# Kernel optimization log

Measured on AMD Instinct MI355X. Metric: run time of the kernel, lower is better.

The kernel has to match this reference:

```python
"""Hybrid streaming-encoder residual block (DEPTH layers) with two parallel linear-attention mixers.

Per layer:
  h = RMSNorm(x)
  one combined input projection of h -> Gated DeltaNet q/k/v/z/beta/a | GLA q/k/v/r/low-rank gate | two branch gates
  branch A: Gated DeltaNet (short causal conv + SiLU on q/k/v, L2-normed q/k, per-head decay, chunked delta rule)
  branch B: GLA (low-rank data-dependent per-key-channel decay, chunked)
  m = sigmoid(gA) * (oA @ P_A) + sigmoid(gB) * (oB @ P_B);  x = x + m @ W_out
  x = x + ConvGLU(RMSNorm(x))  (gate path passes a width-3 causal depthwise conv before SiLU)
Final RMSNorm.

Inputs: x (BATCH, SEQ, D_MODEL) float32 plus per-layer parameters stacked on a leading DEPTH axis.
Output: (BATCH, SEQ, D_MODEL).
"""
import math
import jax, jax.numpy as jnp
from jax import lax
import numpy as np

D_MODEL = 4096
BATCH = 4
SEQ = 2048
DEPTH = 1

CHUNK = 64
DN_HEADS = 16
DN_DK = 128
DN_DV = 128
DN_CONV = 4
DN_KEY = DN_HEADS * DN_DK
DN_VAL = DN_HEADS * DN_DV
DN_QKV = 2 * DN_KEY + DN_VAL
GLA_HEADS = 8
GLA_DK = 128
GLA_DV = 256
GLA_KEY = GLA_HEADS * GLA_DK
GLA_VAL = GLA_HEADS * GLA_DV
GLA_RANK = 16
GLA_TAU = 16
GLA_BLOCK = 16
D_FF = 11008
FFN_CONV = 3
EPS = 1e-6
IN_SIZES = (DN_QKV, DN_VAL, DN_HEADS, DN_HEADS, GLA_KEY, GLA_KEY, GLA_VAL, GLA_VAL, GLA_RANK, D_MODEL, D_MODEL)
IN_COLS = DN_QKV + DN_VAL + 2 * DN_HEADS + 2 * GLA_KEY + 2 * GLA_VAL + GLA_RANK + 2 * D_MODEL


def rms_norm(x, w):
    xf = x.astype(jnp.float32)
    y = xf * lax.rsqrt(jnp.mean(xf * xf, axis=-1, keepdims=True) + EPS)
    return (y * w.astype(jnp.float32)).astype(x.dtype)


def gated_rms_norm(o, w, z):
    of = o.astype(jnp.float32)
    y = of * lax.rsqrt(jnp.mean(of * of, axis=-1, keepdims=True) + EPS)
    return y * w.astype(jnp.float32) * jax.nn.silu(z.astype(jnp.float32))


def l2_norm(x):
    return x * lax.rsqrt(jnp.sum(x * x, axis=-1, keepdims=True) + EPS)


def causal_dwconv(x, w):
    K = w.shape[0]
    T = x.shape[1]
    xp = jnp.pad(x, ((0, 0), (K - 1, 0), (0, 0)))
    y = xp[:, 0:T, :] * w[0]
    for i in range(1, K):
        y = y + xp[:, i:i + T, :] * w[i]
    return y


def gated_deltanet_chunked(q, k, v, beta, g):
    Bsz, T, H, dk = q.shape
    dv = v.shape[-1]
    N = T // CHUNK

    def chunks(t):
        return t.reshape(Bsz, N, CHUNK, H, t.shape[-1]).transpose(1, 0, 3, 2, 4)

    q = chunks(q) * (DN_DK ** -0.5)
    k = chunks(k)
    v = chunks(v)
    beta = chunks(beta[..., None])[..., 0]
    g = chunks(g[..., None])[..., 0]
    b = jnp.cumsum(g, axis=-1)
    tril = jnp.tril(jnp.ones((CHUNK, CHUNK), bool))
    decay = jnp.exp(jnp.where(tril, b[..., :, None] - b[..., None, :], -jnp.inf))
    k_beta = k * beta[..., None]
    a = jnp.einsum('nbhid,nbhjd->nbhij', k_beta, k) * decay
    eye = jnp.broadcast_to(jnp.eye(CHUNK, dtype=jnp.float32), a.shape)
    t_inv = lax.linalg.triangular_solve(a, eye, left_side=True, lower=True, unit_diagonal=True)
    w = t_inv @ (k_beta * jnp.exp(b)[..., None])
    u = t_inv @ (v * beta[..., None])
    att = jnp.einsum('nbhid,nbhjd->nbhij', q, k) * decay

    def step(S, c):
        qc, kc, uc, wc, attc, bc = c
        v_new = uc - wc @ S
        o = (qc * jnp.exp(bc)[..., None]) @ S + attc @ v_new
        b_last = bc[..., -1:]
        S = jnp.exp(b_last)[..., None] * S + jnp.einsum('bhcd,bhce->bhde', kc * jnp.exp(b_last - bc)[..., None], v_new)
        return S, o

    S0 = jnp.zeros((Bsz, H, dk, dv), jnp.float32)
    _, o = lax.scan(step, S0, (q, k, u, w, att, b))
    return o.transpose(1, 0, 3, 2, 4).reshape(Bsz, T, H, dv)


def gla_chunked(q, k, v, gk):
    Bsz, T, H, dk = q.shape
    dv = v.shape[-1]
    N = T // GLA_BLOCK

    def blocks(t):
        return t.reshape(Bsz, N, GLA_BLOCK, H, t.shape[-1]).transpose(1, 0, 3, 2, 4)

    causal = jnp.tril(jnp.ones((GLA_BLOCK, GLA_BLOCK), bool))[:, :, None]

    def step(S, blk):
        qb, kb, vb, gb = blk
        b = jnp.cumsum(gb, axis=2)
        diff = jnp.where(causal, b[:, :, :, None, :] - b[:, :, None, :, :], -jnp.inf)
        att = jnp.sum(qb[:, :, :, None, :] * kb[:, :, None, :, :] * jnp.exp(diff), axis=-1)
        o = jnp.einsum('bhid,bhde->bhie', qb * jnp.exp(b), S) + jnp.einsum('bhij,bhje->bhie', att, vb)
        b_last = b[:, :, -1:, :]
        S = jnp.exp(b_last[:, :, 0, :, None]) * S + jnp.einsum('bhjd,bhje->bhde', kb * jnp.exp(b_last - b), vb)
        return S, o

    S0 = jnp.zeros((Bsz, H, dk, dv), jnp.float32)
    _, o = lax.scan(step, S0, (blocks(q * (GLA_DK ** -0.5)), blocks(k), blocks(v), blocks(gk)))
    return o.transpose(1, 0, 3, 2, 4).reshape(Bsz, T, H, dv)


def mixer_sublayer(x, norm_w, w_in, dn_conv_w, dn_a_log, dn_dt_bias, dn_norm_w,
                   gla_w_alpha2, gla_b_alpha, gla_norm_w, w_branch_dn, w_branch_gla, w_out):
    Bsz, T, _ = x.shape
    f32 = jnp.float32
    h = rms_norm(x, norm_w)
    proj = h @ w_in
    split_at = list(np.cumsum(IN_SIZES)[:-1])
    (dn_qkv, dn_z, dn_b, dn_a, gl_q, gl_k, gl_v, gl_r, gl_lr, gate_dn, gate_gla) = jnp.split(proj, split_at, axis=-1)

    qkv = jax.nn.silu(causal_dwconv(dn_qkv, dn_conv_w)).astype(f32)
    dq, dk, dv = jnp.split(qkv, [DN_KEY, 2 * DN_KEY], axis=-1)
    dq = l2_norm(dq.reshape(Bsz, T, DN_HEADS, DN_DK))
    dk = l2_norm(dk.reshape(Bsz, T, DN_HEADS, DN_DK))
    dv = dv.reshape(Bsz, T, DN_HEADS, DN_DV)
    beta = jax.nn.sigmoid(dn_b.astype(f32))
    g = -jnp.exp(dn_a_log.astype(f32)) * jax.nn.softplus(dn_a.astype(f32) + dn_dt_bias.astype(f32))
    o_dn = gated_deltanet_chunked(dq, dk, dv, beta, g)
    o_dn = gated_rms_norm(o_dn, dn_norm_w, dn_z.reshape(Bsz, T, DN_HEADS, DN_DV))
    o_dn = o_dn.reshape(Bsz, T, DN_VAL).astype(x.dtype)

    gq = gl_q.astype(f32).reshape(Bsz, T, GLA_HEADS, GLA_DK)
    gk_ = gl_k.astype(f32).reshape(Bsz, T, GLA_HEADS, GLA_DK)
    gv = gl_v.astype(f32).reshape(Bsz, T, GLA_HEADS, GLA_DV)
    log_alpha = jax.nn.log_sigmoid((gl_lr @ gla_w_alpha2 + gla_b_alpha).astype(f32)) / GLA_TAU
    log_alpha = log_alpha.reshape(Bsz, T, GLA_HEADS, GLA_DK)
    o_gla = gla_chunked(gq, gk_, gv, log_alpha)
    o_gla = gated_rms_norm(o_gla, gla_norm_w, gl_r.reshape(Bsz, T, GLA_HEADS, GLA_DV))
    o_gla = o_gla.reshape(Bsz, T, GLA_VAL).astype(x.dtype)

    merged = jax.nn.sigmoid(gate_dn) * (o_dn @ w_branch_dn) + jax.nn.sigmoid(gate_gla) * (o_gla @ w_branch_gla)
    return x + merged @ w_out


def ffn_sublayer(x, norm_w, w_ffn_in, ffn_conv_w, ffn_conv_b, w_ffn_out):
    h = rms_norm(x, norm_w)
    gate, up = jnp.split(h @ w_ffn_in, 2, axis=-1)
    gate = causal_dwconv(gate, ffn_conv_w) + ffn_conv_b
    return x + (jax.nn.silu(gate) * up) @ w_ffn_out


def setup_inputs(seed: int = 0) -> dict:
    key = jax.random.key(seed)
    ks = jax.random.split(key, 20)
    f32 = jnp.float32
    L = DEPTH

    def nrm(k, shape, scale):
        return jax.random.normal(k, shape, f32) * scale

    x = jax.random.normal(ks[0], (BATCH, SEQ, D_MODEL), f32)
    norm_mix_w = 1.0 + nrm(ks[1], (L, D_MODEL), 0.01)
    w_in = nrm(ks[2], (L, D_MODEL, IN_COLS), D_MODEL ** -0.5)
    dn_conv_w = nrm(ks[3], (L, DN_CONV, DN_QKV), DN_CONV ** -0.5)
    dn_a_log = jnp.log(jax.random.uniform(ks[4], (L, DN_HEADS), f32, 1.0, 16.0))
    dt = jnp.exp(jax.random.uniform(ks[5], (L, DN_HEADS), f32, math.log(1e-3), math.log(1e-1)))
    dn_dt_bias = dt + jnp.log(-jnp.expm1(-dt))
    dn_norm_w = 1.0 + nrm(ks[6], (L, DN_DV), 0.01)
    gla_w_alpha2 = nrm(ks[7], (L, GLA_RANK, GLA_KEY), GLA_RANK ** -0.5)
    gla_b_alpha = nrm(ks[8], (L, GLA_KEY), 0.01)
    gla_norm_w = 1.0 + nrm(ks[9], (L, GLA_DV), 0.01)
    w_branch_dn = nrm(ks[10], (L, DN_VAL, D_MODEL), DN_VAL ** -0.5)
    w_branch_gla = nrm(ks[11], (L, GLA_VAL, D_MODEL), GLA_VAL ** -0.5)
    w_out = nrm(ks[12], (L, D_MODEL, D_MODEL), D_MODEL ** -0.5)
    norm_ffn_w = 1.0 + nrm(ks[13], (L, D_MODEL), 0.01)
    w_ffn_in = nrm(ks[14], (L, D_MODEL, 2 * D_FF), D_MODEL ** -0.5)
    ffn_conv_w = nrm(ks[15], (L, FFN_CONV, D_FF), FFN_CONV ** -0.5)
    ffn_conv_b = nrm(ks[16], (L, D_FF), 0.01)
    w_ffn_out = nrm(ks[17], (L, D_FF, D_MODEL), D_FF ** -0.5)
    norm_final_w = 1.0 + nrm(ks[18], (D_MODEL,), 0.01)
    return {'x': x, 'norm_mix_w': norm_mix_w, 'w_in': w_in, 'dn_conv_w': dn_conv_w,
            'dn_a_log': dn_a_log, 'dn_dt_bias': dn_dt_bias, 'dn_norm_w': dn_norm_w,
            'gla_w_alpha2': gla_w_alpha2, 'gla_b_alpha': gla_b_alpha, 'gla_norm_w': gla_norm_w,
            'w_branch_dn': w_branch_dn, 'w_branch_gla': w_branch_gla, 'w_out': w_out,
            'norm_ffn_w': norm_ffn_w, 'w_ffn_in': w_ffn_in, 'ffn_conv_w': ffn_conv_w,
            'ffn_conv_b': ffn_conv_b, 'w_ffn_out': w_ffn_out, 'norm_final_w': norm_final_w}


def reference(x, norm_mix_w, w_in, dn_conv_w, dn_a_log, dn_dt_bias, dn_norm_w,
              gla_w_alpha2, gla_b_alpha, gla_norm_w, w_branch_dn, w_branch_gla, w_out,
              norm_ffn_w, w_ffn_in, ffn_conv_w, ffn_conv_b, w_ffn_out, norm_final_w):
    for l in range(DEPTH):
        x = mixer_sublayer(x, norm_mix_w[l], w_in[l], dn_conv_w[l], dn_a_log[l], dn_dt_bias[l], dn_norm_w[l],
                           gla_w_alpha2[l], gla_b_alpha[l], gla_norm_w[l], w_branch_dn[l], w_branch_gla[l], w_out[l])
        x = ffn_sublayer(x, norm_ffn_w[l], w_ffn_in[l], ffn_conv_w[l], ffn_conv_b[l], w_ffn_out[l])
    return rms_norm(x, norm_final_w)
```

## Files before the change

kernel.hip:

```cpp
#define MK_ONE_LAUNCH 1
#include <hip/hip_runtime.h>
#include <cstdio>
#include <cstdint>
namespace pg8 {
#define PG8_LAS __attribute__((address_space(3)))
typedef unsigned short bf16_t;
typedef short bf16x8 __attribute__((ext_vector_type(8)));
typedef float f32x4 __attribute__((ext_vector_type(4)));
typedef unsigned u32x4 __attribute__((ext_vector_type(4)));
constexpr int BM = 256, BK = 64, HALF = 128, HTB = HALF * BK * 2  , STAGE_BYTES = 8 * HTB, NXCD = 8, WGM = 8;

__host__ __device__ __forceinline__ int lds_byte(int r, int c) { const int st = (r >> 4) * 2 + (c >> 5), rr = r & 15, cc = c & 31, ob = rr * 64 + cc * 2; return st * 1024 + (ob ^ (((ob >> 9) & 1) << 5)); }
__host__ __device__ __forceinline__ void stage_rc(int b, int& R, int& C) { const int st = b / 1024, sb = b % 1024, swz = sb ^ (((sb >> 9) & 1) << 5); R = (st >> 1) * 16 + swz / 64; C = (st & 1) * 32 + (swz % 64) / 2; }
__host__ __device__ __forceinline__ int perm32(int rho) { const int n = rho >> 4, i = rho & 15; return 8 * (i >> 2) + 4 * n + (i & 3); }

struct Unit { int pm, pn; };
struct Gemm { const bf16_t* A; const bf16_t* Bt; int M, N, K; };

struct StaticOrder {
    int nM, nN, nwg, G, c;
    __host__ __device__ void init(int M, int N, int G_, int c_) { nM = M / BM; nN = N / BM; nwg = nM * nN; G = G_; c = c_; }
    __host__ __device__ bool next(int i, Unit& u) const {
        const long L = (long)i * G + c; if (L >= nwg) return false;
        int wgid = (int)L; { const int q = nwg / NXCD, r = nwg % NXCD, xcd = wgid % NXCD, off = wgid / NXCD; wgid = (xcd < r ? xcd * (q + 1) : r * (q + 1) + (xcd - r) * q) + off; }
        const int nig = WGM * nN, gid = wgid / nig, fm = gid * WGM, gsz = (nM - fm) < WGM ? (nM - fm) : WGM;
        u.pm = fm + ((wgid % nig) % gsz); u.pn = (wgid % nig) / gsz; return true;
    }
    __device__ __forceinline__ void a_ready(const Unit&) const {}
    __device__ __forceinline__ void done(const Unit&) const {}
};

__device__ __forceinline__ unsigned cvt_pk_bf16(float lo, float hi) { unsigned r; asm volatile("v_cvt_pk_bf16_f32 %0, %1, %2" : "=v"(r) : "v"(lo), "v"(hi)); return r; }
__device__ __forceinline__ float bf_lo(unsigned w) { return __uint_as_float(w << 16); }
__device__ __forceinline__ float bf_hi(unsigned w) { return __uint_as_float(w & 0xffff0000u); }
__device__ __forceinline__ float sigm(float x) { return 1.0f / (1.0f + __expf(-x)); }
enum { EPI_BF16 = 0, EPI_BRA = 1, EPI_BRB = 2, EPI_RES = 3 };
template <int MODE> struct Epi {
    static constexpr bool PERM = true, AFTER_DRAIN = false;
    bf16_t* Ob; int ldo; float* Of; int ldf; const float* R; int ldr; const bf16_t* Gt; int ldg;
    __device__ __forceinline__ void operator()(const f32x4 (&acc)[2][2][4][2], const Unit& u, int wr, int wc, int fr, int fq) const {
        const int row0 = u.pm * BM + wr * 64 + fr, col0 = u.pn * BM + wc * 32 + 8 * fq;
#pragma unroll
        for (int ai = 0; ai < 2; ++ai)
#pragma unroll
            for (int m = 0; m < 4; ++m) { const size_t row = (size_t)(row0 + ai * HALF + m * 16);
#pragma unroll
                for (int bj = 0; bj < 2; ++bj) { const int col = col0 + bj * HALF; f32x4 v0 = acc[ai][bj][m][0], v1 = acc[ai][bj][m][1];
                    if (MODE == EPI_BRA || MODE == EPI_BRB) { const u32x4 g = *(const u32x4*)(Gt + row * ldg + col);
                        v0[0] *= sigm(bf_lo(g.x)); v0[1] *= sigm(bf_hi(g.x)); v0[2] *= sigm(bf_lo(g.y)); v0[3] *= sigm(bf_hi(g.y));
                        v1[0] *= sigm(bf_lo(g.z)); v1[1] *= sigm(bf_hi(g.z)); v1[2] *= sigm(bf_lo(g.w)); v1[3] *= sigm(bf_hi(g.w)); }
                    if (MODE == EPI_BRB) { const float* t = Of + row * ldf + col; v0 += *(const f32x4*)t; v1 += *(const f32x4*)(t + 4); }
                    if (MODE == EPI_RES) { const float* t = R + row * ldr + col; v0 += *(const f32x4*)t; v1 += *(const f32x4*)(t + 4); }
                    if (MODE == EPI_BF16 || MODE == EPI_BRB) { u32x4 w; w.x = cvt_pk_bf16(v0[0], v0[1]); w.y = cvt_pk_bf16(v0[2], v0[3]); w.z = cvt_pk_bf16(v1[0], v1[1]); w.w = cvt_pk_bf16(v1[2], v1[3]);
                        *(u32x4*)(Ob + row * ldo + col) = w; }
                    else { float* o = Of + row * ldf + col; *(f32x4*)o = v0; *(f32x4*)(o + 4) = v1; } }
                asm volatile("" ::: "memory"); }
    }
};

template <class Epi, class Sched, bool ALIGN_EPI = false, bool SP2 = false>
__device__ __forceinline__ void gemm_phase(PG8_LAS unsigned char* lds, const Gemm g, const Sched& S, const Epi& E) {
    const int tid = threadIdx.x, wid = __builtin_amdgcn_readfirstlane(tid >> 6), lane = tid & 63, wr = wid >> 2, wc = wid & 3, fr = lane & 15, fq = lane >> 4;
    const int K = g.K, nt = K / BK;
    unsigned voffA[2], voffB[2];
#pragma unroll
    for (int i = 0; i < 2; ++i) { int R, C; stage_rc(tid * 16 + i * 8192, R, C); const int Rb = Epi::PERM ? ((R & ~31) + perm32(R & 31)) : R;
        voffA[i] = (unsigned)(R * K + C) * 2u; voffB[i] = (unsigned)(Rb * K + C) * 2u; }
    const size_t kstep = (size_t)(BK * 2);
    const size_t hstep = (size_t)HALF * K * 2;
    const size_t tstep = 2 * hstep;
    const unsigned ldsw = (unsigned)wid * 1024u;
    const int aoff = lds_byte(wr * 64 + fr, fq * 8), boff = lds_byte(wc * 32 + fr, fq * 8);
#define PG8_SA(b, h) (((b) * 2 + (h)) * HTB)
#define PG8_SB(b, h) ((4 + (b) * 2 + (h)) * HTB)
#define PG8_STAGE(bufoff, gbase, voff) do { _Pragma("unroll") for (int _i = 0; _i < 2; ++_i) \
        __builtin_amdgcn_global_load_lds((const unsigned*)((const char*)(gbase) + (voff)[_i]), (PG8_LAS unsigned*)(lds + (bufoff) + ldsw + _i * 8192), 16, 0, 0); } while (0)
#define PG8_LDA(dst, b, h) do { _Pragma("unroll") for (int m = 0; m < 4; ++m) _Pragma("unroll") for (int k = 0; k < 2; ++k) dst[m][k] = *(const PG8_LAS bf16x8*)(lds + PG8_SA(b, h) + aoff + m * 2048 + k * 1024); } while (0)
#define PG8_LDB(dst, b, h) do { _Pragma("unroll") for (int n = 0; n < 2; ++n) _Pragma("unroll") for (int k = 0; k < 2; ++k) dst[n][k] = *(const PG8_LAS bf16x8*)(lds + PG8_SB(b, h) + boff + n * 2048 + k * 1024); } while (0)
#define PG8_MMA(ai, bj, At, Bt) do { __builtin_amdgcn_s_setprio(1); _Pragma("unroll") for (int m = 0; m < 4; ++m) _Pragma("unroll") for (int n = 0; n < 2; ++n) _Pragma("unroll") for (int k = 0; k < 2; ++k) \
        acc[ai][bj][m][n] = __builtin_amdgcn_mfma_f32_16x16x32_bf16(Bt[n][k], At[m][k], acc[ai][bj][m][n], 0, 0, 0); __builtin_amdgcn_s_setprio(0); } while (0)
#define PG8_WAIT_V(n) asm volatile("s_waitcnt vmcnt(" #n ")" ::: "memory")
#define PG8_WAIT_L(n) asm volatile("s_waitcnt lgkmcnt(" #n ")" ::: "memory")
#define PG8_BAR __builtin_amdgcn_s_barrier()
#define PG8_SCHED __builtin_amdgcn_sched_barrier(0)
    Unit cur, nxt; int ui = 0;
    if (!S.next(0, cur)) return;
    f32x4 acc[2][2][4][2];
#pragma unroll
    for (int a = 0; a < 2; ++a)
#pragma unroll
        for (int b = 0; b < 2; ++b)
#pragma unroll
            for (int m = 0; m < 4; ++m)
#pragma unroll
                for (int n = 0; n < 2; ++n) acc[a][b][m][n] = (f32x4){0.f, 0.f, 0.f, 0.f};
    bf16x8 At[4][2], B0[2][2], B1[2][2];
    const char* cA = (const char*)g.A + (size_t)cur.pm * tstep; const char* cB = (const char*)g.Bt + (size_t)cur.pn * tstep;
    S.a_ready(cur);
    if constexpr (SP2) {
        PG8_STAGE(PG8_SB(0, 0), cB, voffB); PG8_STAGE(PG8_SB(0, 1), cB + hstep, voffB); PG8_STAGE(PG8_SA(0, 0), cA, voffA); PG8_STAGE(PG8_SA(0, 1), cA + hstep, voffA);
        if (wr == 1) PG8_BAR;
        PG8_WAIT_V(2); PG8_BAR;
        PG8_STAGE(PG8_SB(1, 0), cB + kstep, voffB); PG8_STAGE(PG8_SA(1, 0), cA + kstep, voffA); PG8_STAGE(PG8_SB(1, 1), cB + hstep + kstep, voffB);
        PG8_WAIT_V(6); PG8_BAR;
    } else {
        PG8_STAGE(PG8_SB(0, 0), cB, voffB); PG8_STAGE(PG8_SA(0, 0), cA, voffA); PG8_STAGE(PG8_SB(0, 1), cB + hstep, voffB); PG8_STAGE(PG8_SA(0, 1), cA + hstep, voffA);
        if (wr == 1) PG8_BAR;
        PG8_WAIT_V(4); PG8_BAR;
        PG8_STAGE(PG8_SB(1, 0), cB + kstep, voffB); PG8_STAGE(PG8_SA(1, 0), cA + kstep, voffA); PG8_STAGE(PG8_SB(1, 1), cB + hstep + kstep, voffB);
// ... 41 lines not shown
        if (!has_next) break;
#pragma unroll
        for (int a = 0; a < 2; ++a)
#pragma unroll
            for (int b = 0; b < 2; ++b)
#pragma unroll
                for (int m = 0; m < 4; ++m)
#pragma unroll
                    for (int n = 0; n < 2; ++n) acc[a][b][m][n] = (f32x4){0.f, 0.f, 0.f, 0.f};
        cur = nxt; cA = nA; cB = nB; ++ui;
        if constexpr (ALIGN_EPI) { if (wr == 1) PG8_BAR; }
    }
    PG8_WAIT_V(0);
    if constexpr (!ALIGN_EPI) { if (wr == 0) PG8_BAR; }
    PG8_BAR;
    if constexpr (Epi::AFTER_DRAIN) { E.fused(acc, cur, wr, wc, fr, fq, lds, wid, lane); S.done(cur); }
#undef PG8_SA
#undef PG8_SB
#undef PG8_STAGE
#undef PG8_LDA
#undef PG8_LDB
#undef PG8_MMA
#undef PG8_WAIT_V
#undef PG8_WAIT_L
#undef PG8_BAR
#undef PG8_SCHED
}
}

constexpr int NWAVES = 8;
constexpr int BATCH = 4, SEQ = 2048, D = 4096, M = BATCH * SEQ;
constexpr int DN_H = 16, DN_DK = 128, DN_DV = 128, DN_KEY = 2048, DN_VAL = 2048, DN_QKV = 6144;
constexpr int GL_H = 8, GL_DK = 128, GL_DV = 256, GL_KEY = 1024, GL_VAL = 2048, GL_RANK = 16;
constexpr int DFF = 11008, IN_COLS = 22576;
constexpr float EPS = 1e-6f;
constexpr int PN = 22528;
constexpr int PC_QKV = 0, PC_Z = 6144, PC_GQ = 8192, PC_GK = 9216, PC_GV = 10240, PC_GR = 12288, PC_GATE_DN = 14336, PC_GATE_GLA = 18432;
constexpr int PSM = 64;
constexpr int NGU = 2 * DFF;

constexpr size_t MiB = 1u << 20;
constexpr size_t WS_CTL = 0, CTL_ZERO_BYTES = 1 * MiB;
constexpr size_t WS_WIN = 1 * MiB, WS_WSM = 177 * MiB, WS_WBDN = 178 * MiB, WS_WBGLA = 194 * MiB, WS_WOUT = 210 * MiB, WS_WFIN = 242 * MiB, WS_WFOUT = 414 * MiB;
constexpr size_t WS_H = 500 * MiB, WS_PROJ = 564 * MiB, WS_PSMALL = 916 * MiB;
constexpr size_t WS_DW = 918 * MiB, WS_DQE = 950 * MiB, WS_DKT = 982 * MiB, WS_DAT = 1014 * MiB, WS_DU = 1030 * MiB, WS_DDL = 1094 * MiB;
constexpr size_t WS_GQE = 1096 * MiB, WS_GKT = 1112 * MiB, WS_GAT = 1128 * MiB, WS_GVT = 1136 * MiB, WS_GDL = 1168 * MiB;
constexpr size_t WS_EK = 1170 * MiB;
constexpr size_t WS_QF = 918 * MiB, WS_KF = 982 * MiB, WS_VF = 1046 * MiB, WS_BETA = 1094 * MiB, WS_G = WS_BETA + 512 * 1024;
constexpr size_t WS_ODN = 1208 * MiB, WS_OGLA = 1272 * MiB, WS_ONDN = 1336 * MiB, WS_ONGLA = 1368 * MiB, WS_END = 1400 * MiB;
constexpr size_t WS_TMP = 918 * MiB, WS_MERGED = 1046 * MiB, WS_X1 = 1110 * MiB, WS_GU = WS_PROJ, WS_HID = WS_WIN;
static_assert(WS_WIN + (size_t)PN * D * 2 <= WS_WSM && WS_WFIN + (size_t)NGU * D * 2 <= WS_WFOUT && WS_WFOUT + (size_t)D * DFF * 2 <= WS_H, "ws map (weights)");
static_assert(WS_PROJ + (size_t)M * PN * 2 <= WS_PSMALL && WS_GU + (size_t)M * NGU * 2 <= WS_PSMALL && WS_HID + (size_t)M * DFF * 2 <= WS_WSM, "ws map (activations)");
static_assert(WS_X1 + (size_t)M * D * 4 <= WS_ONDN, "ws map (x1)");
constexpr int CW_BAR = 4096;

constexpr int RING_OFF = 0, RING_BYTES = 131072;
constexpr int LDSCTL_OFF = RING_BYTES, MISC_OFF = LDSCTL_OFF + 320;
constexpr int LDS_BYTES = 147456;

#define GAS __attribute__((address_space(1)))
#define LAS __attribute__((address_space(3)))
typedef unsigned short bf16;
typedef unsigned v4u __attribute__((ext_vector_type(4)));
typedef unsigned v2u __attribute__((ext_vector_type(2)));
typedef float f32x4 __attribute__((ext_vector_type(4)));
typedef float f32x2 __attribute__((ext_vector_type(2)));
typedef short bf16x8 __attribute__((ext_vector_type(8)));
typedef GAS unsigned gu32;
#define RLX_AGENT __ATOMIC_RELAXED, __HIP_MEMORY_SCOPE_AGENT
#define LDS_WAIT() asm volatile("s_waitcnt lgkmcnt(0)" ::: "memory")
#define VM_WAIT() asm volatile("s_waitcnt vmcnt(0)" ::: "memory")
__device__ __forceinline__ unsigned f2bf(float f) { unsigned u = __builtin_bit_cast(unsigned, f); return (u + 0x7fffu + ((u >> 16) & 1u)) >> 16; }
__device__ __forceinline__ unsigned pk2(float lo, float hi) { return f2bf(lo) | (f2bf(hi) << 16); }
__device__ __forceinline__ float bflo(unsigned w) { return __uint_as_float(w << 16); }
__device__ __forceinline__ float bfhi(unsigned w) { return __uint_as_float(w & 0xffff0000u); }
__device__ __forceinline__ float bf1(bf16 b) { return __uint_as_float((unsigned)b << 16); }
__device__ __forceinline__ float sigmoid_f(float x) { return 1.0f / (1.0f + expf(-x)); }
__device__ __forceinline__ float silu_f(float x) { return x / (1.0f + expf(-x)); }
__device__ __forceinline__ float softplus_f(float x) { return fmaxf(x, 0.f) + log1pf(expf(-fabsf(x))); }
__device__ __forceinline__ float logsigmoid_f(float x) { return fminf(x, 0.f) - log1pf(expf(-fabsf(x))); }
__device__ __forceinline__ float wave_sum(float v) {
#pragma unroll
    for (int o = 1; o < 64; o <<= 1) v += __shfl_xor(v, o);
    return v;
}

#define XB_TMO      128
#define XB_XCNT(j)  (256  + 64 * (j))
#define XB_XSUB(j)  (1280 + 64 * (j))
#define XB_XGEN(j)  (2304 + 64 * (j))
#define XB_TOP      3328
#define XB_TOPGEN   3392
#define XCD_BAR_WORDS 3456
#define XB_SPIN_CAP (1u << 18)

__device__ __forceinline__ unsigned xb_ld(unsigned* p)              { return __hip_atomic_load(p, __ATOMIC_RELAXED, __HIP_MEMORY_SCOPE_AGENT); }
__device__ __forceinline__ unsigned xb_add(unsigned* p, unsigned v) { return __hip_atomic_fetch_add(p, v, __ATOMIC_RELAXED, __HIP_MEMORY_SCOPE_AGENT); }
__device__ __forceinline__ unsigned xb_xcc_id() { return (unsigned)__builtin_amdgcn_s_getreg((3 << 11) | 20) & 0xFu; }
#define XB_SPIN(cond, bar) do { unsigned _sp = 0; while (cond) { __builtin_amdgcn_s_sleep(1); \
    if ((++_sp & 255u) == 0u) { if (xb_ld(&(bar)[XB_TMO])) break; if (_sp > XB_SPIN_CAP) { atomicAdd(&(bar)[XB_TMO], 1u); break; } } } } while (0)

struct XcdBarrier {
    unsigned* bar; unsigned x;
    volatile LAS unsigned* st;
};

__device__ __forceinline__ XcdBarrier xcd_barrier_post(unsigned* bar, volatile LAS unsigned* st) {
    XcdBarrier b; b.bar = bar; b.x = xb_xcc_id(); b.st = st;
    if (threadIdx.x == 0) (void)xb_add(&bar[XB_XCNT(b.x)], 1u);
    return b;
// ... 500 lines not shown
            float ov = (o0 + o1) + (o2 + o3); ov += __shfl_xor(ov, 1);
            if (half == 0) ODN[oc + e] = ov;
        }
    } else if (wg < 64) {
        const int e = tid >> 1, half = tid & 1, bh = wg - 32, b = bh >> 3, h = bh & 7;
        const bf16* PROJ = (const bf16*)(F.ws + WS_PROJ); const float* EK = (const float*)(F.ws + WS_EK); float* OGLA = (float*)(F.ws + WS_OGLA);
        float S[64];
#pragma unroll
        for (int d = 0; d < 64; ++d) S[d] = 0.f;
        const int ee = tid & 127, role = tid >> 7;
        size_t tg = (size_t)b * SEQ;
        float a0 = (role == 0) ? EK[tg * GL_KEY + h * 128 + ee] : (role == 1) ? bf1(PROJ[tg * PN + PC_GK + h * 128 + ee]) : bf1(PROJ[tg * PN + PC_GQ + h * 128 + ee]) * 0.08838834764831845f;
        float vr = bf1(PROJ[tg * PN + PC_GV + h * 256 + e]);
        for (int t = 0; t < SEQ; ++t) {
            LAS float* buf = sh + (t & 1) * 384;
            if (role < 3) buf[tid] = a0;
            const float v = vr; const size_t tc = tg;
            if (t + 1 < SEQ) { ++tg; a0 = (role == 0) ? EK[tg * GL_KEY + h * 128 + ee] : (role == 1) ? bf1(PROJ[tg * PN + PC_GK + h * 128 + ee]) : bf1(PROJ[tg * PN + PC_GQ + h * 128 + ee]) * 0.08838834764831845f;
                vr = bf1(PROJ[tg * PN + PC_GV + h * 256 + e]); }
            __syncthreads();
            const LAS float* gp = buf + 64 * half;
            float o0 = 0.f, o1 = 0.f, o2 = 0.f, o3 = 0.f;
#pragma unroll
            for (int d = 0; d < 64; d += 4) { const f32x4 g4 = *(const LAS f32x4*)(gp + d); const f32x4 k4 = *(const LAS f32x4*)(gp + 128 + d); const f32x4 q4 = *(const LAS f32x4*)(gp + 256 + d);
                S[d] = g4.x * S[d] + k4.x * v; S[d + 1] = g4.y * S[d + 1] + k4.y * v; S[d + 2] = g4.z * S[d + 2] + k4.z * v; S[d + 3] = g4.w * S[d + 3] + k4.w * v;
                o0 += q4.x * S[d]; o1 += q4.y * S[d + 1]; o2 += q4.z * S[d + 2]; o3 += q4.w * S[d + 3]; }
            float ov = (o0 + o1) + (o2 + o3); ov += __shfl_xor(ov, 1);
            if (half == 0) OGLA[tc * GL_VAL + h * 256 + e] = ov;
        }
    }
}

__device__ __forceinline__ void p4_gated_norm(Frame& F) {
    const int gw = F.vcu * NWAVES + F.wave, NGW = F.G * NWAVES, lane = F.lane;
    const bf16* PROJ = (const bf16*)(F.ws + WS_PROJ); const float* ODN = (const float*)(F.ws + WS_ODN); const float* OGLA = (const float*)(F.ws + WS_OGLA);
    bf16* ONDN = (bf16*)(F.ws + WS_ONDN); bf16* ONGLA = (bf16*)(F.ws + WS_ONGLA);
    const f32x2 wd = *(const GAS f32x2*)(F.in[I_DN_NORM] + 2 * lane); const f32x4 wg = *(const GAS f32x4*)(F.in[I_GL_NORM] + 4 * lane);
    for (int tg = gw; tg < M; tg += NGW) {
        f32x2 v[16]; unsigned z[16]; f32x4 u[8]; v2u r[8];
#pragma unroll
        for (int h = 0; h < 16; ++h) { v[h] = *(const GAS f32x2*)(ODN + (size_t)tg * DN_VAL + h * 128 + 2 * lane); z[h] = *(const GAS unsigned*)(PROJ + (size_t)tg * PN + PC_Z + h * 128 + 2 * lane); }
#pragma unroll
        for (int h = 0; h < 8; ++h) { u[h] = *(const GAS f32x4*)(OGLA + (size_t)tg * GL_VAL + h * 256 + 4 * lane); r[h] = *(const GAS v2u*)(PROJ + (size_t)tg * PN + PC_GR + h * 256 + 4 * lane); }
#pragma unroll
        for (int h = 0; h < 16; ++h) { const float rstd = 1.0f / sqrtf(wave_sum(v[h].x * v[h].x + v[h].y * v[h].y) * (1.f / 128.f) + EPS);
            *(GAS unsigned*)(ONDN + (size_t)tg * DN_VAL + h * 128 + 2 * lane) = pk2(v[h].x * rstd * wd.x * silu_fast(bflo(z[h])), v[h].y * rstd * wd.y * silu_fast(bfhi(z[h]))); }
#pragma unroll
        for (int h = 0; h < 8; ++h) { const float rstd = 1.0f / sqrtf(wave_sum((u[h].x * u[h].x + u[h].y * u[h].y) + (u[h].z * u[h].z + u[h].w * u[h].w)) * (1.f / 256.f) + EPS);
            v2u ob; ob.x = pk2(u[h].x * rstd * wg.x * silu_fast(bflo(r[h].x)), u[h].y * rstd * wg.y * silu_fast(bfhi(r[h].x))); ob.y = pk2(u[h].z * rstd * wg.z * silu_fast(bflo(r[h].y)), u[h].w * rstd * wg.w * silu_fast(bfhi(r[h].y)));
            *(GAS v2u*)(ONGLA + (size_t)tg * GL_VAL + h * 256 + 4 * lane) = ob; }
    }
}

__device__ __forceinline__ void p9_convglu(Frame& F) {
    const bf16* GU = (const bf16*)(F.ws + WS_GU); bf16* HID = (bf16*)(F.ws + WS_HID);
    const float* cw = F.in[I_FFN_CW]; const float* cb = F.in[I_FFN_CB];
    const size_t gt = (size_t)F.vcu * (NWAVES * 64) + F.tid, NT = (size_t)F.G * NWAVES * 64;
    constexpr int CG = DFF / 8;
    for (size_t id = gt; id < (size_t)(M / 4) * CG; id += NT) {
        const int strip = (int)(id / CG), cg = (int)(id % CG), c0 = 8 * cg, j = c0 >> 7, i = c0 & 127, tg0 = 4 * strip;
        const bool head = (tg0 & (SEQ - 1)) == 0;
        const bf16* gp = GU + (size_t)tg0 * NGU + 256 * j + i;
        v4u g[6], up[4];
#pragma unroll
        for (int k = 0; k < 6; ++k) g[k] = *(const GAS v4u*)(gp + (ptrdiff_t)((head && k < 2) ? 0 : k - 2) * NGU);
#pragma unroll
        for (int k = 0; k < 4; ++k) up[k] = *(const GAS v4u*)(gp + (size_t)k * NGU + 128);
        f32x4 w[3][2]; f32x4 bb[2];
#pragma unroll
        for (int k = 0; k < 3; ++k) { w[k][0] = *(const GAS f32x4*)(cw + (size_t)k * DFF + c0); w[k][1] = *(const GAS f32x4*)(cw + (size_t)k * DFF + c0 + 4); }
        bb[0] = *(const GAS f32x4*)(cb + c0); bb[1] = *(const GAS f32x4*)(cb + c0 + 4);
        if (head) { g[0] = (v4u){0u, 0u, 0u, 0u}; g[1] = (v4u){0u, 0u, 0u, 0u}; }
#pragma unroll
        for (int r = 0; r < 4; ++r) {
            float y[8];
#pragma unroll
            for (int q = 0; q < 8; ++q) y[q] = bb[q >> 2][q & 3];
#pragma unroll
            for (int k = 0; k < 3; ++k) { const v4u x = g[r + k];
                y[0] += w[k][0].x * bflo(x.x); y[1] += w[k][0].y * bfhi(x.x); y[2] += w[k][0].z * bflo(x.y); y[3] += w[k][0].w * bfhi(x.y);
                y[4] += w[k][1].x * bflo(x.z); y[5] += w[k][1].y * bfhi(x.z); y[6] += w[k][1].z * bflo(x.w); y[7] += w[k][1].w * bfhi(x.w); }
            const v4u u = up[r];
            v4u o; o.x = pk2(silu_fast(y[0]) * bflo(u.x), silu_fast(y[1]) * bfhi(u.x)); o.y = pk2(silu_fast(y[2]) * bflo(u.y), silu_fast(y[3]) * bfhi(u.y));
            o.z = pk2(silu_fast(y[4]) * bflo(u.z), silu_fast(y[5]) * bfhi(u.z)); o.w = pk2(silu_fast(y[6]) * bflo(u.w), silu_fast(y[7]) * bfhi(u.w));
            *(GAS v4u*)(HID + (size_t)(tg0 + r) * DFF + c0) = o;
        }
    }
}

#ifndef MK_ONE_LAUNCH
#define MK_ONE_LAUNCH 0
#endif
constexpr int N_PHASES = 12;
struct Args { const float* in[19]; float* out; unsigned char* ws; int ph_lo, ph_hi; };
__global__ void __launch_bounds__(NWAVES * 64, 2) mk_fwd(Args args) {
    extern __shared__ __attribute__((aligned(16))) unsigned char lds[];
    Frame F;
    F.lds = (LAS unsigned char*)lds;
    F.MISC = (volatile LAS unsigned*)(F.lds + MISC_OFF);
    F.tid = threadIdx.x; F.lane = F.tid & 63; F.wave = __builtin_amdgcn_readfirstlane(F.tid >> 6);
    F.G = gridDim.x; { const int bx = blockIdx.x; F.vcu = (F.G % 8 == 0) ? (bx % 8) * (F.G / 8) + bx / 8 : bx; }
    F.ws = args.ws; F.ctl = (gu32*)(args.ws + WS_CTL); F.out = args.out;
#pragma unroll
    for (int i = 0; i < 19; ++i) F.in[i] = args.in[i];
    for (int u = F.tid; u < (LDS_BYTES - LDSCTL_OFF) / 4; u += NWAVES * 64) ((LAS unsigned*)(F.lds + LDSCTL_OFF))[u] = 0u;
    __syncthreads();
    XcdBarrier bar; bar.bar = (unsigned*)(F.ctl + CW_BAR); bar.x = 0; bar.st = nullptr;
    if (MK_ONE_LAUNCH) bar = xcd_barrier_post((unsigned*)(F.ctl + CW_BAR), F.MISC + 8);
    const int lo = args.ph_lo, hi = args.ph_hi;
#define IN(k) (lo <= (k) && (k) < hi)
#define SEAM(k) do { if (IN(k) && IN((k) + 1)) xcd_barrier(bar); } while (0)
    bf16* H = (bf16*)(F.ws + WS_H); bf16* PROJ = (bf16*)(F.ws + WS_PROJ);

#ifndef PROBE_MASK
#define PROBE_MASK 0
#endif
#define RUN_PHASE(k, ...) do { if (IN(k)) { __VA_ARGS__ } if ((PROBE_MASK >> (k)) & 1) { if (IN(k)) { __VA_ARGS__ } } } while (0)
    RUN_PHASE(0, p0_prologue(F);); SEAM(0);
    RUN_PHASE(1,
        p1_skinny(F);
        pg8::Gemm g{H, (const bf16*)(F.ws + WS_WIN), M, PN, D}; pg8::StaticOrder S; S.init(M, PN, F.G, (int)blockIdx.x);
        pg8::Epi<pg8::EPI_BF16> E{PROJ, PN, nullptr, 0, nullptr, 0, nullptr, 0};
        pg8::gemm_phase<pg8::Epi<pg8::EPI_BF16>, pg8::StaticOrder, true, true>(F.lds + RING_OFF, g, S, E);
    ); SEAM(1);
    RUN_PHASE(2, p2_prep(F);); SEAM(2);
    RUN_PHASE(3,
        for (int task = F.vcu; task < 256; task += F.G) {
            if (task < 128) {
#if CHUNK_DN
                scan_task<true>(F, task >> 1, task & 1);
#else
                if (task < 32) p3_scan_naive(F, task);
#endif
            } else {
#if CHUNK_GLA
                scan_task<false>(F, (task - 128) >> 2, (task - 128) & 3);
#else
                if (task < 160) p3_scan_naive(F, task - 96);
#endif
            }
        }
    ); SEAM(3);
    RUN_PHASE(4, p4_gated_norm(F);); SEAM(4);
    RUN_PHASE(5,
        { pg8::Gemm g{(const bf16*)(F.ws + WS_ONDN), (const bf16*)(F.ws + WS_WBDN), M, D, DN_VAL}; pg8::StaticOrder S; S.init(M, D, F.G, (int)blockIdx.x);
          pg8::Epi<pg8::EPI_BRA> E{nullptr, 0, (float*)(F.ws + WS_TMP), D, nullptr, 0, PROJ + PC_GATE_DN, PN};
          pg8::gemm_phase<pg8::Epi<pg8::EPI_BRA>, pg8::StaticOrder, true, true>(F.lds + RING_OFF, g, S, E); }
        { pg8::Gemm g{(const bf16*)(F.ws + WS_ONGLA), (const bf16*)(F.ws + WS_WBGLA), M, D, GL_VAL}; pg8::StaticOrder S; S.init(M, D, F.G, (int)blockIdx.x);
          pg8::Epi<pg8::EPI_BRB> E{(bf16*)(F.ws + WS_MERGED), D, (float*)(F.ws + WS_TMP), D, nullptr, 0, PROJ + PC_GATE_GLA, PN};
          pg8::gemm_phase<pg8::Epi<pg8::EPI_BRB>, pg8::StaticOrder, true, true>(F.lds + RING_OFF, g, S, E); }
    ); SEAM(5);
    RUN_PHASE(6,
        pg8::Gemm g{(const bf16*)(F.ws + WS_MERGED), (const bf16*)(F.ws + WS_WOUT), M, D, D}; pg8::StaticOrder S; S.init(M, D, F.G, (int)blockIdx.x);
        pg8::Epi<pg8::EPI_RES> E{nullptr, 0, (float*)(F.ws + WS_X1), D, F.in[I_X], D, nullptr, 0};
        pg8::gemm_phase<pg8::Epi<pg8::EPI_RES>, pg8::StaticOrder, true, true>(F.lds + RING_OFF, g, S, E);
    ); SEAM(6);
    RUN_PHASE(7, { const int gw = F.vcu * NWAVES + F.wave; const int NGW = F.G * NWAVES; const float* X1 = (const float*)(F.ws + WS_X1);
        for (int m = gw; m < M; m += NGW) rms_row(X1 + (size_t)m * D, F.in[I_NORM_FFN], H + (size_t)m * D, nullptr, F.lane); }); SEAM(7);
    RUN_PHASE(8,
        pg8::Gemm g{H, (const bf16*)(F.ws + WS_WFIN), M, NGU, D}; pg8::StaticOrder S; S.init(M, NGU, F.G, (int)blockIdx.x);
        pg8::Epi<pg8::EPI_BF16> E{(bf16*)(F.ws + WS_GU), NGU, nullptr, 0, nullptr, 0, nullptr, 0};
        pg8::gemm_phase<pg8::Epi<pg8::EPI_BF16>, pg8::StaticOrder, true, true>(F.lds + RING_OFF, g, S, E);
    ); SEAM(8);
    RUN_PHASE(9, p9_convglu(F);); SEAM(9);
    RUN_PHASE(10,
        pg8::Gemm g{(const bf16*)(F.ws + WS_HID), (const bf16*)(F.ws + WS_WFOUT), M, D, DFF}; pg8::StaticOrder S; S.init(M, D, F.G, (int)blockIdx.x);
        pg8::Epi<pg8::EPI_RES> E{nullptr, 0, F.out, D, (const float*)(F.ws + WS_X1), D, nullptr, 0};
        pg8::gemm_phase<pg8::Epi<pg8::EPI_RES>, pg8::StaticOrder, true, true>(F.lds + RING_OFF, g, S, E);
    ); SEAM(10);
    if (IN(11)) { const int gw = F.vcu * NWAVES + F.wave, NGW = F.G * NWAVES;
        for (int m = gw; m < M; m += NGW) rms_row(F.out + (size_t)m * D, F.in[I_NORM_FIN], nullptr, F.out + (size_t)m * D, F.lane); }
#undef IN
#undef SEAM
}

extern "C" void kernel_launch(void* const* d_in, const int* in_sizes, int n_in, void* d_out, int out_size, void* d_ws, size_t ws_size, hipStream_t stream) {
    static int grid = 0;
    if (grid == 0) {
        if (n_in != 19 || in_sizes[0] != M * D || out_size != M * D || ws_size < WS_END) { fprintf(stderr, "kernel_launch: unexpected shapes: n_in %d in0 %d out %d ws %zu (need %zu)\n", n_in, n_in > 0 ? in_sizes[0] : -1, out_size, ws_size, (size_t)WS_END); grid = -1; return; }
        int dev = 0, cus = 0, per_cu = 0;
        if (hipGetDevice(&dev) != hipSuccess || hipDeviceGetAttribute(&cus, hipDeviceAttributeMultiprocessorCount, dev) != hipSuccess) { grid = -1; return; }
        if (hipFuncSetAttribute((const void*)mk_fwd, hipFuncAttributeMaxDynamicSharedMemorySize, LDS_BYTES) != hipSuccess) { fprintf(stderr, "kernel_launch: hipFuncSetAttribute failed\n"); grid = -1; return; }
        if (hipOccupancyMaxActiveBlocksPerMultiprocessor(&per_cu, (const void*)mk_fwd, NWAVES * 64, LDS_BYTES) != hipSuccess || per_cu < 1) fprintf(stderr, "kernel_launch: occupancy query says %d\n", per_cu);
        (void)hipGetLastError();
        grid = cus;
    }
    if (grid < 0) return;
    if (hipMemsetAsync((char*)d_ws + WS_CTL, 0, CTL_ZERO_BYTES, stream) != hipSuccess) return;
    Args a{};
    for (int i = 0; i < 19; ++i) a.in[i] = (const float*)d_in[i];
    a.out = (float*)d_out; a.ws = (unsigned char*)d_ws;
#if MK_ONE_LAUNCH
    a.ph_lo = 0; a.ph_hi = N_PHASES;
    hipLaunchKernelGGL(mk_fwd, dim3(grid), dim3(NWAVES * 64), LDS_BYTES, stream, a);
#else
    for (int p = 0; p < N_PHASES; ++p) { a.ph_lo = p; a.ph_hi = p + 1; hipLaunchKernelGGL(mk_fwd, dim3(grid), dim3(NWAVES * 64), LDS_BYTES, stream, a); }
#endif
}
```

Baseline: 4.525 ms.

## Fuse ConvGLU causal conv and SiLU gating into FFN-in GEMM epilogue

The FFN input GEMM epilogue now applies the width-3 causal depthwise conv, SiLU and up-projection multiply directly to the accumulators and writes the bf16 hidden activations. It uses DPP lane shifts plus a small LDS exchange of boundary rows between warps. This removes the round trip of writing and rereading the full gate/up tensor. Rows at 256-row tile boundaries are stored as fp32 head/tail halos and patched by a small fixup phase. The cost is a barrier inside the epilogue, heavier epilogue register pressure, and fragile boundary logic. Separately, sigmoid now uses a hardware reciprocal.

```diff
diff --git a/kernel.hip b/kernel.hip
--- a/kernel.hip
+++ b/kernel.hip
@@ -33,7 +33,11 @@
 __device__ __forceinline__ unsigned cvt_pk_bf16(float lo, float hi) { unsigned r; asm volatile("v_cvt_pk_bf16_f32 %0, %1, %2" : "=v"(r) : "v"(lo), "v"(hi)); return r; }
 __device__ __forceinline__ float bf_lo(unsigned w) { return __uint_as_float(w << 16); }
 __device__ __forceinline__ float bf_hi(unsigned w) { return __uint_as_float(w & 0xffff0000u); }
-__device__ __forceinline__ float sigm(float x) { return 1.0f / (1.0f + __expf(-x)); }
+__device__ __forceinline__ float sigm(float x) { return __builtin_amdgcn_rcpf(1.0f + __expf(-x)); }
+template <int N> __device__ __forceinline__ float dpp_shr(float old, float x) { return __int_as_float(__builtin_amdgcn_update_dpp(__float_as_int(old), __float_as_int(x), 0x110 + N, 0xf, 0xf, false)); }
+template <int N> __device__ __forceinline__ float dpp_shl(float x) { return __int_as_float(__builtin_amdgcn_update_dpp(0, __float_as_int(x), 0x100 + N, 0xf, 0xf, true)); }
+#define PG8_DPP_SHR(old, x, n) dpp_shr<n>((old), (x))
+#define PG8_DPP_SHL(x, n) dpp_shl<n>((x))
 enum { EPI_BF16 = 0, EPI_BRA = 1, EPI_BRB = 2, EPI_RES = 3 };
 template <int MODE> struct Epi {
     static constexpr bool PERM = true, AFTER_DRAIN = false;
@@ -55,6 +59,49 @@
                         *(u32x4*)(Ob + row * ldo + col) = w; }
                     else { float* o = Of + row * ldf + col; *(f32x4*)o = v0; *(f32x4*)(o + 4) = v1; } }
                 asm volatile("" ::: "memory"); }
+    }
+};
+
+struct EpiGlu {
+    static constexpr bool PERM = true, AFTER_DRAIN = false;
+    bf16_t* HID; int ldh; const float* cw; const float* cb; int nch; float* GTAIL; float* GHEAD; float* UHEAD; PG8_LAS float* xl;
+    __device__ __forceinline__ void operator()(const f32x4 (&acc)[2][2][4][2], const Unit& u, int wr, int wc, int fr, int fq) const {
+        const int ch0 = u.pn * 128 + wc * 32 + 8 * fq;
+        if (fr >= 14) {
+#pragma unroll
+            for (int ai = 0; ai < 2; ++ai) { PG8_LAS float* d = xl + ((wr * 4 + wc) * 2 + ai) * 64 + (fr - 14) * 32 + 8 * fq; *(PG8_LAS f32x4*)d = acc[ai][0][3][0]; *(PG8_LAS f32x4*)(d + 4) = acc[ai][0][3][1]; }
+        }
+        asm volatile("s_waitcnt lgkmcnt(0)" ::: "memory"); __builtin_amdgcn_s_barrier(); asm volatile("" ::: "memory");
+        f32x4 w[3][2], bb[2];
+#pragma unroll
+        for (int k = 0; k < 3; ++k) { w[k][0] = *(const f32x4*)(cw + (size_t)k * nch + ch0); w[k][1] = *(const f32x4*)(cw + (size_t)k * nch + ch0 + 4); }
+        bb[0] = *(const f32x4*)(cb + ch0); bb[1] = *(const f32x4*)(cb + ch0 + 4);
+#pragma unroll
+        for (int ai = 0; ai < 2; ++ai) {
+            f32x4 p1[2], p2[2];
+            { f32x4 t0 = (f32x4){0.f, 0.f, 0.f, 0.f}, t1 = t0;
+              if (!(ai == 0 && wr == 0)) { const int pwr = wr ^ 1, pai = (wr == 1) ? ai : ai - 1; const PG8_LAS float* sp = xl + ((pwr * 4 + wc) * 2 + pai) * 64 + (fr & 1) * 32 + 8 * fq; t0 = *(const PG8_LAS f32x4*)sp; t1 = *(const PG8_LAS f32x4*)(sp + 4); }
+#pragma unroll
+              for (int j = 0; j < 4; ++j) { p1[0][j] = PG8_DPP_SHL(t0[j], 15); p1[1][j] = PG8_DPP_SHL(t1[j], 15); p2[0][j] = PG8_DPP_SHL(t0[j], 14); p2[1][j] = PG8_DPP_SHL(t1[j], 14); } }
+#pragma unroll
+            for (int m = 0; m < 4; ++m) {
+                const size_t row = (size_t)(u.pm * BM + ai * HALF + wr * 64 + m * 16 + fr);
+                f32x4 hv[2];
+#pragma unroll
+                for (int n = 0; n < 2; ++n)
+#pragma unroll
+                    for (int j = 0; j < 4; ++j) { const float g = acc[ai][0][m][n][j];
+                        const float g1 = PG8_DPP_SHR(p1[n][j], g, 1), g2 = PG8_DPP_SHR(p2[n][j], g, 2);
+                        p1[n][j] = PG8_DPP_SHL(g, 15); p2[n][j] = PG8_DPP_SHL(g, 14);
+                        const float y = bb[n][j] + w[0][n][j] * g2 + w[1][n][j] * g1 + w[2][n][j] * g;
+                        hv[n][j] = y * __builtin_amdgcn_rcpf(1.0f + __expf(-y)) * acc[ai][1][m][n][j]; }
+                u32x4 o; o.x = cvt_pk_bf16(hv[0][0], hv[0][1]); o.y = cvt_pk_bf16(hv[0][2], hv[0][3]); o.z = cvt_pk_bf16(hv[1][0], hv[1][1]); o.w = cvt_pk_bf16(hv[1][2], hv[1][3]);
+                *(u32x4*)(HID + row * ldh + ch0) = o;
+            }
+        }
+        if (wr == 0 && fr < 2) { float* g = GHEAD + ((size_t)u.pm * 2 + fr) * nch + ch0; float* q = UHEAD + ((size_t)u.pm * 2 + fr) * nch + ch0;
+            *(f32x4*)g = acc[0][0][0][0]; *(f32x4*)(g + 4) = acc[0][0][0][1]; *(f32x4*)q = acc[0][1][0][0]; *(f32x4*)(q + 4) = acc[0][1][0][1]; }
+        if (wr == 1 && fr >= 14) { float* g = GTAIL + ((size_t)u.pm * 2 + (fr - 14)) * nch + ch0; *(f32x4*)g = acc[1][0][3][0]; *(f32x4*)(g + 4) = acc[1][0][3][1]; }
     }
 };
 
@@ -202,10 +249,12 @@
 static_assert(WS_WIN + (size_t)PN * D * 2 <= WS_WSM && WS_WFIN + (size_t)NGU * D * 2 <= WS_WFOUT && WS_WFOUT + (size_t)D * DFF * 2 <= WS_H, "ws map (weights)");
 static_assert(WS_PROJ + (size_t)M * PN * 2 <= WS_PSMALL && WS_GU + (size_t)M * NGU * 2 <= WS_PSMALL && WS_HID + (size_t)M * DFF * 2 <= WS_WSM, "ws map (activations)");
 static_assert(WS_X1 + (size_t)M * D * 4 <= WS_ONDN, "ws map (x1)");
+constexpr size_t WS_GTAIL = WS_MERGED, WS_GHEAD = WS_MERGED + 4 * MiB, WS_UHEAD = WS_MERGED + 8 * MiB;
 constexpr int CW_BAR = 4096;
 
 constexpr int RING_OFF = 0, RING_BYTES = 131072;
 constexpr int LDSCTL_OFF = RING_BYTES, MISC_OFF = LDSCTL_OFF + 320;
+constexpr int XL_OFF = LDSCTL_OFF + 1024;
 constexpr int LDS_BYTES = 147456;
 
 #define GAS __attribute__((address_space(1)))
@@ -812,39 +861,23 @@
     }
 }
 
-__device__ __forceinline__ void p9_convglu(Frame& F) {
-    const bf16* GU = (const bf16*)(F.ws + WS_GU); bf16* HID = (bf16*)(F.ws + WS_HID);
+__device__ __forceinline__ void p9_glu_fixup(Frame& F) {
+    bf16* HID = (bf16*)(F.ws + WS_HID); const float* GTAIL = (const float*)(F.ws + WS_GTAIL); const float* GHEAD = (const float*)(F.ws + WS_GHEAD); const float* UHEAD = (const float*)(F.ws + WS_UHEAD);
     const float* cw = F.in[I_FFN_CW]; const float* cb = F.in[I_FFN_CB];
-    const size_t gt = (size_t)F.vcu * (NWAVES * 64) + F.tid, NT = (size_t)F.G * NWAVES * 64;
-    constexpr int CG = DFF / 8;
-    for (size_t id = gt; id < (size_t)(M / 4) * CG; id += NT) {
-        const int strip = (int)(id / CG), cg = (int)(id % CG), c0 = 8 * cg, j = c0 >> 7, i = c0 & 127, tg0 = 4 * strip;
-        const bool head = (tg0 & (SEQ - 1)) == 0;
-        const bf16* gp = GU + (size_t)tg0 * NGU + 256 * j + i;
-        v4u g[6], up[4];
-#pragma unroll
-        for (int k = 0; k < 6; ++k) g[k] = *(const GAS v4u*)(gp + (ptrdiff_t)((head && k < 2) ? 0 : k - 2) * NGU);
-#pragma unroll
-        for (int k = 0; k < 4; ++k) up[k] = *(const GAS v4u*)(gp + (size_t)k * NGU + 128);
-        f32x4 w[3][2]; f32x4 bb[2];
-#pragma unroll
-        for (int k = 0; k < 3; ++k) { w[k][0] = *(const GAS f32x4*)(cw + (size_t)k * DFF + c0); w[k][1] = *(const GAS f32x4*)(cw + (size_t)k * DFF + c0 + 4); }
-        bb[0] = *(const GAS f32x4*)(cb + c0); bb[1] = *(const GAS f32x4*)(cb + c0 + 4);
-        if (head) { g[0] = (v4u){0u, 0u, 0u, 0u}; g[1] = (v4u){0u, 0u, 0u, 0u}; }
-#pragma unroll
-        for (int r = 0; r < 4; ++r) {
-            float y[8];
-#pragma unroll
-            for (int q = 0; q < 8; ++q) y[q] = bb[q >> 2][q & 3];
-#pragma unroll
-            for (int k = 0; k < 3; ++k) { const v4u x = g[r + k];
-                y[0] += w[k][0].x * bflo(x.x); y[1] += w[k][0].y * bfhi(x.x); y[2] += w[k][0].z * bflo(x.y); y[3] += w[k][0].w * bfhi(x.y);
-                y[4] += w[k][1].x * bflo(x.z); y[5] += w[k][1].y * bfhi(x.z); y[6] += w[k][1].z * bflo(x.w); y[7] += w[k][1].w * bfhi(x.w); }
-            const v4u u = up[r];
-            v4u o; o.x = pk2(silu_fast(y[0]) * bflo(u.x), silu_fast(y[1]) * bfhi(u.x)); o.y = pk2(silu_fast(y[2]) * bflo(u.y), silu_fast(y[3]) * bfhi(u.y));
-            o.z = pk2(silu_fast(y[4]) * bflo(u.z), silu_fast(y[5]) * bfhi(u.z)); o.w = pk2(silu_fast(y[6]) * bflo(u.w), silu_fast(y[7]) * bfhi(u.w));
-            *(GAS v4u*)(HID + (size_t)(tg0 + r) * DFF + c0) = o;
-        }
+    const int gt = F.vcu * (NWAVES * 64) + F.tid, NT = F.G * NWAVES * 64;
+    constexpr int CG = DFF / 4;
+    for (int id = gt; id < (M / 256) * 2 * CG; id += NT) {
+        const int pm = id / (2 * CG), rr = (id / CG) & 1, c0 = 4 * (id % CG);
+        const bool first = (pm & 7) == 0;
+        const f32x4 z = (f32x4){0.f, 0.f, 0.f, 0.f};
+        const f32x4 t0 = first ? z : *(const GAS f32x4*)(GTAIL + ((size_t)(first ? 0 : pm - 1) * 2 + 0) * DFF + c0), t1 = first ? z : *(const GAS f32x4*)(GTAIL + ((size_t)(first ? 0 : pm - 1) * 2 + 1) * DFF + c0);
+        const f32x4 h0 = *(const GAS f32x4*)(GHEAD + ((size_t)pm * 2 + 0) * DFF + c0), h1 = *(const GAS f32x4*)(GHEAD + ((size_t)pm * 2 + 1) * DFF + c0);
+        const f32x4 up = *(const GAS f32x4*)(UHEAD + ((size_t)pm * 2 + rr) * DFF + c0);
+        const f32x4 w0 = *(const GAS f32x4*)(cw + c0), w1 = *(const GAS f32x4*)(cw + DFF + c0), w2 = *(const GAS f32x4*)(cw + 2 * DFF + c0), bb = *(const GAS f32x4*)(cb + c0);
+        const f32x4 g2 = rr ? t1 : t0, g1 = rr ? h0 : t1, g0 = rr ? h1 : h0;
+        const f32x4 y = bb + w0 * g2 + w1 * g1 + w2 * g0;
+        v2u o; o.x = pk2(silu_fast(y.x) * up.x, silu_fast(y.y) * up.y); o.y = pk2(silu_fast(y.z) * up.z, silu_fast(y.w) * up.w);
+        *(GAS v2u*)(HID + (size_t)(pm * 256 + rr) * DFF + c0) = o;
     }
 }
 
@@ -919,10 +952,10 @@
         for (int m = gw; m < M; m += NGW) rms_row(X1 + (size_t)m * D, F.in[I_NORM_FFN], H + (size_t)m * D, nullptr, F.lane); }); SEAM(7);
     RUN_PHASE(8,
         pg8::Gemm g{H, (const bf16*)(F.ws + WS_WFIN), M, NGU, D}; pg8::StaticOrder S; S.init(M, NGU, F.G, (int)blockIdx.x);
-        pg8::Epi<pg8::EPI_BF16> E{(bf16*)(F.ws + WS_GU), NGU, nullptr, 0, nullptr, 0, nullptr, 0};
-        pg8::gemm_phase<pg8::Epi<pg8::EPI_BF16>, pg8::StaticOrder, true, true>(F.lds + RING_OFF, g, S, E);
+        pg8::EpiGlu E{(bf16*)(F.ws + WS_HID), DFF, F.in[I_FFN_CW], F.in[I_FFN_CB], DFF, (float*)(F.ws + WS_GTAIL), (float*)(F.ws + WS_GHEAD), (float*)(F.ws + WS_UHEAD), (LAS float*)(F.lds + XL_OFF)};
+        pg8::gemm_phase<pg8::EpiGlu, pg8::StaticOrder, true, true>(F.lds + RING_OFF, g, S, E);
     ); SEAM(8);
-    RUN_PHASE(9, p9_convglu(F);); SEAM(9);
+    RUN_PHASE(9, p9_glu_fixup(F);); SEAM(9);
     RUN_PHASE(10,
         pg8::Gemm g{(const bf16*)(F.ws + WS_HID), (const bf16*)(F.ws + WS_WFOUT), M, D, DFF}; pg8::StaticOrder S; S.init(M, D, F.G, (int)blockIdx.x);
         pg8::Epi<pg8::EPI_RES> E{nullptr, 0, F.out, D, (const float*)(F.ws + WS_X1), D, nullptr, 0};
```

Result: faster. 4.424 ms (-2.2%).
